# Performance work log

Measured on AMD Instinct MI355X. Metric: run time of the kernel, lower is better.

The kernel has to match this reference:

```python
"""One inference step of a 1-layer hybrid streaming encoder (chunk-causal, CHUNK=64 frames).

Layer: adaLN-modulated RMSNorm -> parallel token mixers on the same normalised input
(A: HGRN2 gated linear recurrence with state expansion; B: chunked attention over own chunk
+ 8 previous chunks with a learned clipped relative-position bias), each branch projected to
D_MODEL, merged by per-channel sigmoid gates from the input, one output projection, gated residual;
then adaLN-modulated RMSNorm -> SwiGLU FFN, gated residual. Final RMSNorm.

Inputs:
  x_prompt (BATCH, SEQ, D_MODEL), x_sample (DEC_BATCH, DEC_SEQ, D_MODEL)
  c_prompt (BATCH, D_MODEL), c_sample (DEC_BATCH, D_MODEL)
  state_hgrn (DEPTH, DEC_BATCH, H_A, DK_A, DV_A)            recurrent matrix state of mixer A
  cache_k, cache_v (DEPTH, DEC_BATCH, min(WINDOW, PAST_LEN), H_B, DH_B)  newest rows of mixer B
  weights (leading DEPTH axis), norm_final (D_MODEL,)
Returns the tuple
  (y_prompt (BATCH, SEQ, D_MODEL),
   y_sample (DEC_BATCH, DEC_SEQ, D_MODEL),
   state_hgrn_prompt (DEPTH, BATCH, H_A, DK_A, DV_A),
   cache_k_prompt, cache_v_prompt (DEPTH, BATCH, min(WINDOW, SEQ), H_B, DH_B),
   state_hgrn_sample (DEPTH, DEC_BATCH, H_A, DK_A, DV_A),
   cache_k_sample, cache_v_sample (DEPTH, DEC_BATCH, DEC_SEQ, H_B, DH_B))
"""
import jax, jax.numpy as jnp
from jax import lax
import numpy as np

D_MODEL = 1024
BATCH = 2
SEQ = 16384
DEPTH = 1
DEC_BATCH = 32
DEC_SEQ = 64
PAST_LEN = 2048

CHUNK = 64
H_A = 4
DK_A = 128
DV_A = 128
K_A = H_A * DK_A
V_A = H_A * DV_A
H_B = 8
DH_B = 64
W_B = H_B * DH_B
N_PAST_CHUNKS = 8
WINDOW = N_PAST_CHUNKS * CHUNK
REL_CLIP = 128
NUM_REL = CHUNK + REL_CLIP
D_FF = -(-8 * D_MODEL // (3 * 256)) * 256
SPLIT_SIZES = [K_A, K_A, V_A, V_A, W_B, W_B, W_B, D_MODEL, D_MODEL]
IN_COLS = int(sum(SPLIT_SIZES))
EPS = 1e-6
NEG = -1e30


def rmsnorm(x, g):
    xf = x.astype(jnp.float32)
    y = xf * lax.rsqrt(jnp.mean(xf * xf, axis=-1, keepdims=True) + EPS) * g.astype(jnp.float32)
    return y.astype(x.dtype)


def hgrn2_recurrence(q, logf, k, v, s0):
    b, l = q.shape[:2]
    c = CHUNK if l % CHUNK == 0 else l
    n = l // c

    def to_chunks(t):
        return t.reshape(b, n, c, *t.shape[2:]).swapaxes(0, 1)

    tri = jnp.tril(jnp.ones((c, c), dtype=bool))

    def step(s, inp):
        qc, lfc, kc, vc = inp
        cum = jnp.cumsum(lfc, axis=1)
        tot = cum[:, -1]
        ref = cum[:, c // 2][:, None]
        a = jnp.einsum('bthk,bshk->bhts', qc * jnp.exp(cum - ref), kc * jnp.exp(ref - cum))
        a = jnp.where(tri, a, 0.0)
        o = (jnp.einsum('bhts,bshv->bthv', a, vc)
             + jnp.einsum('bthk,bhkv->bthv', qc * jnp.exp(cum), s))
        s_new = (jnp.exp(tot)[..., None] * s
                 + jnp.einsum('bshk,bshv->bhkv', kc * jnp.exp(tot[:, None] - cum), vc))
        return s_new, o

    s_fin, o = lax.scan(step, s0, (to_chunks(q), to_chunks(logf), to_chunks(k), to_chunks(v)))
    o = o.swapaxes(0, 1).reshape(b, l, *o.shape[3:])
    return o, s_fin


def band_attention(q, k, v, q_pos, k_pos, rel_bias):
    s = jnp.einsum('bqhd,bkhd->bhqk', q, k).astype(jnp.float32) * (DH_B ** -0.5)
    dist = q_pos[:, None] - k_pos[None, :]
    bias = rel_bias.astype(jnp.float32)[:, jnp.clip(dist, -(CHUNK - 1), REL_CLIP) + (CHUNK - 1)]
    qc = (q_pos // CHUNK)[:, None]
    kc = (k_pos // CHUNK)[None, :]
    mask = (k_pos[None, :] >= 0) & (kc <= qc) & (qc - kc <= N_PAST_CHUNKS)
    s = jnp.where(mask[None, None], s + bias[None], NEG)
    p = jax.nn.softmax(s, axis=-1).astype(v.dtype)
    return jnp.einsum('bhqk,bkhd->bqhd', p, v)


def prompt_band_attention(q, k, v, rel_bias):
    b, l, h, d = q.shape
    n = l // CHUNK
    pad = ((0, 0), (WINDOW, 0), (0, 0), (0, 0))
    kp = jnp.pad(k, pad)
    vp = jnp.pad(v, pad)

    def one_chunk(i):
        start = i * CHUNK
        qc = lax.dynamic_slice_in_dim(q, start, CHUNK, axis=1)
        kc = lax.dynamic_slice_in_dim(kp, start, WINDOW + CHUNK, axis=1)
        vc = lax.dynamic_slice_in_dim(vp, start, WINDOW + CHUNK, axis=1)
        q_pos = start + jnp.arange(CHUNK, dtype=jnp.int32)
        k_pos = start - WINDOW + jnp.arange(WINDOW + CHUNK, dtype=jnp.int32)
        return band_attention(qc, kc, vc, q_pos, k_pos, rel_bias)

    o = lax.map(one_chunk, jnp.arange(n, dtype=jnp.int32))
    return o.swapaxes(0, 1).reshape(b, l, h, d)


def mixer(h, lb, w_in, hgrn_out_norm, w_branch_a, rel_bias, w_branch_b, w_out, s0, kv_cache):
    b, l, _ = h.shape
    p = h @ w_in
    qa, fa, ia, ga, qb, kb, vb, gate_a, gate_b = jnp.split(
        p, list(np.cumsum(SPLIT_SIZES)[:-1]), axis=-1)
    f = lb + (1.0 - lb) * jax.nn.sigmoid(fa.astype(jnp.float32))
    logf = jnp.log(f).reshape(b, l, H_A, DK_A)
    k_a = (1.0 - f).reshape(b, l, H_A, DK_A)
    q_a = jax.nn.silu(qa.astype(jnp.float32)).reshape(b, l, H_A, DK_A)
    v_a = ia.astype(jnp.float32).reshape(b, l, H_A, DV_A)
    o_a, s_fin = hgrn2_recurrence(q_a, logf, k_a, v_a, s0.astype(jnp.float32))
    o_a = o_a * lax.rsqrt(jnp.mean(o_a * o_a, axis=-1, keepdims=True) + EPS)
    o_a = (o_a.reshape(b, l, V_A) * hgrn_out_norm.astype(jnp.float32)).astype(h.dtype)
    y_a = (o_a * jax.nn.silu(ga)) @ w_branch_a
    q_b = qb.reshape(b, l, H_B, DH_B)
    k_b = kb.reshape(b, l, H_B, DH_B)
    v_b = vb.reshape(b, l, H_B, DH_B)
    if kv_cache is None:
        o_b = prompt_band_attention(q_b, k_b, v_b, rel_bias)
        keep = min(WINDOW, l)
        k_rows, v_rows = k_b[:, l - keep:], v_b[:, l - keep:]
    else:
        ck, cv = kv_cache
        w = ck.shape[1]
        q_pos = PAST_LEN + jnp.arange(l, dtype=jnp.int32)
        k_pos = jnp.concatenate([PAST_LEN - w + jnp.arange(w, dtype=jnp.int32), q_pos])
        o_b = band_attention(q_b, jnp.concatenate([ck, k_b], axis=1),
                             jnp.concatenate([cv, v_b], axis=1), q_pos, k_pos, rel_bias)
        k_rows, v_rows = k_b, v_b
    y_b = o_b.reshape(b, l, W_B) @ w_branch_b
    y = (jax.nn.sigmoid(gate_a) * y_a + jax.nn.sigmoid(gate_b) * y_b) @ w_out
    return y, s_fin.astype(h.dtype), k_rows, v_rows


def trunk(x, c, states, caches_k, caches_v, w_ada, b_ada, norm_mix, w_in, hgrn_lb_logits,
          hgrn_out_norm, w_branch_a, rel_bias, w_branch_b, w_out, norm_ffn, w_ffn_in,
          w_ffn_out, norm_final):
    b = x.shape[0]
    lb_all = jnp.cumsum(jax.nn.softmax(hgrn_lb_logits.astype(jnp.float32), axis=0), axis=0)
    new_s, new_k, new_v = [], [], []
    for layer in range(DEPTH):
        mod = jax.nn.silu(c) @ w_ada[layer] + b_ada[layer]
        sh1, sc1, g1, sh2, sc2, g2 = jnp.split(mod[:, None, :], 6, axis=-1)
        h = rmsnorm(x, norm_mix[layer]) * (1.0 + sc1) + sh1
        if states is None:
            s0 = jnp.zeros((b, H_A, DK_A, DV_A), jnp.float32)
            kv = None
        else:
            s0 = states[layer]
            kv = (caches_k[layer], caches_v[layer])
        y, s_fin, k_rows, v_rows = mixer(h, lb_all[layer], w_in[layer], hgrn_out_norm[layer],
                                         w_branch_a[layer], rel_bias[layer], w_branch_b[layer],
                                         w_out[layer], s0, kv)
        x = x + g1 * y
        h = rmsnorm(x, norm_ffn[layer]) * (1.0 + sc2) + sh2
        a, u = jnp.split(h @ w_ffn_in[layer], 2, axis=-1)
        x = x + g2 * ((jax.nn.silu(a) * u) @ w_ffn_out[layer])
        new_s.append(s_fin)
        new_k.append(k_rows)
        new_v.append(v_rows)
    return rmsnorm(x, norm_final), jnp.stack(new_s), jnp.stack(new_k), jnp.stack(new_v)


def setup_inputs(seed: int = 0) -> dict:
    key = jax.random.key(seed)
    ks = jax.random.split(key, 24)
    f32 = jnp.float32

    def nrm(k, shape, scale=1.0):
        return jax.random.normal(k, shape, f32) * scale

    cache_rows = min(WINDOW, PAST_LEN)
    return {
        'x_prompt': nrm(ks[0], (BATCH, SEQ, D_MODEL)),
        'x_sample': nrm(ks[1], (DEC_BATCH, DEC_SEQ, D_MODEL)),
        'c_prompt': nrm(ks[2], (BATCH, D_MODEL)),
        'c_sample': nrm(ks[3], (DEC_BATCH, D_MODEL)),
        'state_hgrn': nrm(ks[4], (DEPTH, DEC_BATCH, H_A, DK_A, DV_A), 0.5),
        'cache_k': nrm(ks[5], (DEPTH, DEC_BATCH, cache_rows, H_B, DH_B)),
        'cache_v': nrm(ks[6], (DEPTH, DEC_BATCH, cache_rows, H_B, DH_B)),
        'w_ada': nrm(ks[7], (DEPTH, D_MODEL, 6 * D_MODEL), 0.5 * D_MODEL ** -0.5),
        'b_ada': nrm(ks[8], (DEPTH, 6 * D_MODEL), 0.02),
        'norm_mix': 1.0 + nrm(ks[9], (DEPTH, D_MODEL), 0.05),
        'w_in': nrm(ks[10], (DEPTH, D_MODEL, IN_COLS), D_MODEL ** -0.5),
        'hgrn_lb_logits': nrm(ks[11], (DEPTH + 1, K_A), 0.1),
        'hgrn_out_norm': 1.0 + nrm(ks[12], (DEPTH, V_A), 0.05),
        'w_branch_a': nrm(ks[13], (DEPTH, V_A, D_MODEL), V_A ** -0.5),
        'rel_bias': nrm(ks[14], (DEPTH, H_B, NUM_REL), 0.5),
        'w_branch_b': nrm(ks[15], (DEPTH, W_B, D_MODEL), W_B ** -0.5),
        'w_out': nrm(ks[16], (DEPTH, D_MODEL, D_MODEL), D_MODEL ** -0.5),
        'norm_ffn': 1.0 + nrm(ks[17], (DEPTH, D_MODEL), 0.05),
        'w_ffn_in': nrm(ks[18], (DEPTH, D_MODEL, 2 * D_FF), D_MODEL ** -0.5),
        'w_ffn_out': nrm(ks[19], (DEPTH, D_FF, D_MODEL), D_FF ** -0.5),
        'norm_final': 1.0 + nrm(ks[20], (D_MODEL,), 0.05),
    }


def reference(x_prompt, x_sample, c_prompt, c_sample, state_hgrn, cache_k, cache_v, w_ada, b_ada,
              norm_mix, w_in, hgrn_lb_logits, hgrn_out_norm, w_branch_a, rel_bias, w_branch_b,
              w_out, norm_ffn, w_ffn_in, w_ffn_out, norm_final):
    y_prompt, s_p, k_p, v_p = trunk(x_prompt, c_prompt, None, None, None, w_ada, b_ada, norm_mix,
                                    w_in, hgrn_lb_logits, hgrn_out_norm, w_branch_a, rel_bias,
                                    w_branch_b, w_out, norm_ffn, w_ffn_in, w_ffn_out, norm_final)
    y_sample, s_s, k_s, v_s = trunk(x_sample, c_sample, state_hgrn, cache_k, cache_v, w_ada, b_ada,
                                    norm_mix, w_in, hgrn_lb_logits, hgrn_out_norm, w_branch_a,
                                    rel_bias, w_branch_b, w_out, norm_ffn, w_ffn_in, w_ffn_out,
                                    norm_final)
    return (y_prompt, y_sample, s_p, k_p, v_p, s_s, k_s, v_s)
```

## Files before the change

### kernel.hip

```cpp
#include <hip/hip_runtime.h>
#include <hip/hip_cooperative_groups.h>
#include <cstdio>
#include <cstdint>
namespace cg = cooperative_groups;
#ifndef PROBE_DUP
#define PROBE_DUP 0
#endif

#define DI __device__ __forceinline__
#define LAS __attribute__((address_space(3)))
typedef unsigned short bf16_t;
typedef short bf16x8 __attribute__((ext_vector_type(8)));
typedef float f32x4 __attribute__((ext_vector_type(4)));
typedef float f32x2 __attribute__((ext_vector_type(2)));
typedef float f32x16 __attribute__((ext_vector_type(16)));
typedef unsigned u32x4 __attribute__((ext_vector_type(4)));
typedef unsigned u32x2 __attribute__((ext_vector_type(2)));
typedef __bf16 bf2_t __attribute__((ext_vector_type(2)));

constexpr int D = 1024, TP = 32768, TS = 2048, T = TP + TS, NCH = T / 64, NBATCH = 34;
constexpr int INC = 5632, FF = 2816;
constexpr float EPS = 1e-6f, LOG2E = 1.4426950408889634f;
constexpr size_t OFF_Y = 0, OFF_SP = (size_t)T * D, OFF_KP = OFF_SP + 131072, OFF_VP = OFF_KP + 524288, OFF_SS = OFF_VP + 524288,
                 OFF_KS = OFF_SS + 2097152, OFF_VS = OFF_KS + 1048576, OUT_TOTAL = OFF_VS + 1048576;
// ... 318 lines not shown
#pragma unroll
                for (int bj = 0; bj < 2; ++bj) { f32x4 v0 = acc[ai][bj][m][0], v1 = acc[ai][bj][m][1]; const u32x4 g = b[m][bj];
                    v0[0] *= bflo(g[0]); v0[1] *= bfhi(g[0]); v0[2] *= bflo(g[1]); v0[3] *= bfhi(g[1]);
                    v1[0] *= bflo(g[2]); v1[1] *= bfhi(g[2]); v1[2] *= bflo(g[3]); v1[3] *= bfhi(g[3]);
                    *(u32x4*)(Mo + base + (size_t)(ai * 128 + m * 16) * 1024 + bj * 128) = pack_row8(v0, v1); }
            __builtin_amdgcn_sched_barrier(0); }
    }
};

template <bool BASE_BF16> struct EpiRes {
    static constexpr bool PERM = true, MIDK = false;
    const float *xp, *xs; const bf16_t* xb; bf16_t* xo; const float* gmod;
    DI void operator()(Acc& acc, const Unit& u, int wr, int wc, int fr, int fq) const {
        { const int t_ = fresh_tid(); fr = t_ & 15; fq = (t_ >> 4) & 3; }
        const int colb = u.pn * 256 + wc * 32 + 8 * fq;
#pragma unroll
        for (int ai = 0; ai < 2; ++ai) { const int r0 = u.pm * 256 + ai * 128 + wr * 64 + fr;
            const float* g = gmod + (size_t)batch_of(r0) * 6144 + colb;
            f32x4 gv[2][2];
#pragma unroll
            for (int bj = 0; bj < 2; ++bj) { gv[bj][0] = *(const f32x4*)(g + bj * 128); gv[bj][1] = *(const f32x4*)(g + bj * 128 + 4); }
            bf16_t* orow = xo + (size_t)r0 * D + colb;
            if constexpr (BASE_BF16) {
                const bf16_t* xr = xb + (size_t)r0 * D + colb; u32x4 xv[4][2];
#pragma unroll
                for (int m = 0; m < 4; ++m)
#pragma unroll
                    for (int bj = 0; bj < 2; ++bj) xv[m][bj] = *(const u32x4*)(xr + (size_t)m * 16 * D + bj * 128);
#pragma unroll
                for (int m = 0; m < 4; ++m)
#pragma unroll
                    for (int bj = 0; bj < 2; ++bj) { const u32x4 x = xv[m][bj]; const f32x4 a0 = acc[ai][bj][m][0] * gv[bj][0], a1 = acc[ai][bj][m][1] * gv[bj][1];
                        f32x4 v0 = {bflo(x[0]) + a0[0], bfhi(x[0]) + a0[1], bflo(x[1]) + a0[2], bfhi(x[1]) + a0[3]}, v1 = {bflo(x[2]) + a1[0], bfhi(x[2]) + a1[1], bflo(x[3]) + a1[2], bfhi(x[3]) + a1[3]};
                        *(u32x4*)(orow + (size_t)m * 16 * D + bj * 128) = pack_row8(v0, v1); }
            } else {
                const float* xr = (r0 < TP ? xp + (size_t)r0 * D : xs + (size_t)(r0 - TP) * D) + colb; f32x4 xv[4][2][2];
#pragma unroll
                for (int m = 0; m < 4; ++m)
#pragma unroll
                    for (int bj = 0; bj < 2; ++bj) { xv[m][bj][0] = *(const f32x4*)(xr + (size_t)m * 16 * D + bj * 128); xv[m][bj][1] = *(const f32x4*)(xr + (size_t)m * 16 * D + bj * 128 + 4); }
#pragma unroll
                for (int m = 0; m < 4; ++m)
#pragma unroll
                    for (int bj = 0; bj < 2; ++bj) *(u32x4*)(orow + (size_t)m * 16 * D + bj * 128) = pack_row8(xv[m][bj][0] + gv[bj][0] * acc[ai][bj][m][0], xv[m][bj][1] + gv[bj][1] * acc[ai][bj][m][1]);
            }
            __builtin_amdgcn_sched_barrier(0); }
    }
};

struct EpiPart {
    static constexpr bool PERM = false, MIDK = false;
    float* part; int row0;
    DI void operator()(Acc& acc, const Unit& u, int wr, int wc, int fr, int fq) const {
        { const int t_ = fresh_tid(); fr = t_ & 15; fq = (t_ >> 4) & 3; }
#pragma unroll
        for (int ai = 0; ai < 2; ++ai)
#pragma unroll
            for (int m = 0; m < 4; ++m) { float* prow = part + (size_t)(u.pm * 256 + ai * 128 + wr * 64 + m * 16 + fr - row0) * D + u.pn * 256 + wc * 32 + 4 * fq;
#pragma unroll
                for (int bj = 0; bj < 2; ++bj)
#pragma unroll
                    for (int n = 0; n < 2; ++n) *(f32x4*)(prow + bj * 128 + n * 16) = acc[ai][bj][m][n];
                __builtin_amdgcn_sched_barrier(0); }
    }
};

struct EpiFfnIn {
    static constexpr bool PERM = true, MIDK = false;
    bf16_t* HID;
    DI void operator()(Acc& acc, const Unit& u, int wr, int wc, int fr, int fq) const {
        { const int t_ = fresh_tid(); fr = t_ & 15; fq = (t_ >> 4) & 3; }
        bf16_t* base = HID + (size_t)(u.pm * 256 + wr * 64 + fr) * FF + u.pn * 128 + wc * 32 + 8 * fq;
#pragma unroll
        for (int ai = 0; ai < 2; ++ai)
#pragma unroll
            for (int m = 0; m < 4; ++m) { f32x4 v0, v1;
#pragma unroll
                for (int j = 0; j < 4; ++j) { v0[j] = silu(acc[ai][0][m][0][j]) * acc[ai][1][m][0][j]; v1[j] = silu(acc[ai][0][m][1][j]) * acc[ai][1][m][1][j]; }
                *(u32x4*)(base + (size_t)(ai * 128 + m * 16) * FF) = pack_row8(v0, v1); __builtin_amdgcn_sched_barrier(0); }
    }
};

DI void transpose_item(const float* W, int N, bf16_t* WT, int pitch, int koff, int k0, int n0, int drow0, LAS float* scr, int lane) {
#pragma unroll 8
    for (int i = 0; i < 32; ++i) { const int kk = 2 * i + (lane >> 5); scr[kk * 33 + (lane & 31)] = W[(size_t)(k0 + kk) * N + n0 + (lane & 31)]; }
    asm volatile("s_waitcnt lgkmcnt(0)" ::: "memory");
    const int c = lane & 7;
#pragma unroll
    for (int j = 0; j < 4; ++j) { const int n = (lane >> 3) + 8 * j; const LAS float* s = scr + (8 * c) * 33 + n;
        u32x4 o; o.x = pk2(s[0 * 33], s[1 * 33]); o.y = pk2(s[2 * 33], s[3 * 33]); o.z = pk2(s[4 * 33], s[5 * 33]); o.w = pk2(s[6 * 33], s[7 * 33]);
        *(u32x4*)(WT + (size_t)(drow0 + n) * pitch + koff + k0 + 8 * c) = o; }
    asm volatile("s_waitcnt lgkmcnt(0)" ::: "memory");
}
DI void phase_prep(const Params& p, LAS unsigned char* lds) {
    const int tid = fresh_tid(), lane = tid & 63, wave = __builtin_amdgcn_readfirstlane(tid >> 6);
    LAS float* scr = (LAS float*)(lds + wave * 16384);
    const int gw = blockIdx.x * 8 + wave, NGW = gridDim.x * 8;
    unsigned char* ws = p.ws;
    constexpr int I_ADA = 16 * 192, I_IN = 16 * 176, I_A = 8 * 32, I_O = 16 * 32, I_FI = 16 * 176, I_FO = 44 * 32;
    constexpr int NIT = I_ADA + I_IN + 2 * I_A + I_O + I_FI + I_FO;
    for (int it = gw; it < NIT; it += NGW) {
        int r = it;
        if (r < I_ADA) { const int kb = r / 192, nb = r % 192; transpose_item(p.w_ada, 6144, (bf16_t*)(ws + WS_WADA), 1024, 0, 64 * kb, 32 * nb, 32 * nb, scr, lane); continue; } r -= I_ADA;
        if (r < I_IN) { const int kb = r / 176, nb = r % 176, n0 = 32 * nb; int dr = n0;
            if (n0 >= 3584) { const int j = n0 < 4608 ? n0 - 3584 : n0 - 4608; dr = 3584 + 256 * (j >> 7) + (j & 127) + (n0 < 4608 ? 0 : 128); }
            transpose_item(p.w_in, INC, (bf16_t*)(ws + WS_WIN), 1024, 0, 64 * kb, n0, dr, scr, lane); continue; } r -= I_IN;
        if (r < I_A) { const int kb = r / 32, nb = r % 32; transpose_item(p.w_a, 1024, (bf16_t*)(ws + WS_WAB), 1024, 0, 64 * kb, 32 * nb, 32 * nb, scr, lane); continue; } r -= I_A;
        if (r < I_A) { const int kb = r / 32, nb = r % 32; transpose_item(p.w_b, 1024, (bf16_t*)(ws + WS_WAB), 1024, 512, 64 * kb, 32 * nb, 32 * nb, scr, lane); continue; } r -= I_A;
        if (r < I_O) { const int kb = r / 32, nb = r % 32; transpose_item(p.w_out, 1024, (bf16_t*)(ws + WS_WO), 1024, 0, 64 * kb, 32 * nb, 32 * nb, scr, lane); continue; } r -= I_O;
        if (r < I_FI) { const int kb = r / 176, nb = r % 176; const int n0 = 32 * nb; const int j0 = n0 < FF ? n0 : n0 - FF;
            transpose_item(p.w_ffn_in, INC, (bf16_t*)(ws + WS_WFI), 1024, 0, 64 * kb, n0, 256 * (j0 >> 7) + (j0 & 127) + (n0 < FF ? 0 : 128), scr, lane); continue; } r -= I_FI;
        { const int kb = r / 32, nb = r % 32; transpose_item(p.w_ffn_out, 1024, (bf16_t*)(ws + WS_WFO), FF, 0, 64 * kb, 32 * nb, 32 * nb, scr, lane); }
    }
    bf16_t* SC = (bf16_t*)(ws + WS_SC);
    for (int i = blockIdx.x * 512 + tid; i < 256 * 1024 / 2; i += gridDim.x * 512) { const int row = (2 * i) >> 10, col = (2 * i) & 1023; float a = 0.f, b = 0.f;
        if (row < NBATCH) { const float* c = row < 2 ? p.c_prompt + row * D : p.c_sample + (row - 2) * D; a = silu(c[col]); b = silu(c[col + 1]); }
        ((unsigned*)SC)[i] = pk2(a, b); }
}

DI float wave_sum(float v) {
#pragma unroll
    for (int o = 1; o < 64; o <<= 1) v += __shfl_xor(v, o);
    return v;
}
DI void phase_norm_mod(const float* xp, const float* xs, const float* nw, const float* mod, int sh_off, int sc_off, bf16_t* H) {
    const int tid = fresh_tid(), lane = tid & 63, wave = __builtin_amdgcn_readfirstlane(tid >> 6);
    const int gw = blockIdx.x * 8 + wave, NGW = gridDim.x * 8;
    for (int r = gw; r < T; r += NGW) {
        const float* xr = r < TP ? xp + (size_t)r * D : xs + (size_t)(r - TP) * D; const float* mb = mod + (size_t)batch_of(r) * 6144;
        f32x4 v[4]; float s = 0.f;
#pragma unroll
        for (int j = 0; j < 4; ++j) { v[j] = *(const f32x4*)(xr + 4 * lane + 256 * j); s += (v[j][0] * v[j][0] + v[j][1] * v[j][1]) + (v[j][2] * v[j][2] + v[j][3] * v[j][3]); }
        const float rstd = __builtin_amdgcn_rsqf(wave_sum(s) * (1.f / D) + EPS);
#pragma unroll
        for (int j = 0; j < 4; ++j) { const int col = 4 * lane + 256 * j; const f32x4 w = *(const f32x4*)(nw + col), sc = *(const f32x4*)(mb + sc_off + col), sh = *(const f32x4*)(mb + sh_off + col);
            const f32x4 h = v[j] * rstd * w * (sc + 1.f) + sh; u32x2 o; o.x = pk2(h[0], h[1]); o.y = pk2(h[2], h[3]);
            *(u32x2*)(H + (size_t)r * D + col) = o; }
    }
}
DI void phase_norm_mod_b(const bf16_t* xb, const float* nw, const float* mod, int sh_off, int sc_off, bf16_t* H, int r_lo = 0, int r_hi = T, int b_lo = 0) {
    const int tid = fresh_tid(), lane = tid & 63, wave = __builtin_amdgcn_readfirstlane(tid >> 6);
    const int gw = ((int)blockIdx.x - b_lo) * 8 + wave, NGW = ((int)gridDim.x - b_lo) * 8;
    for (int r = r_lo + gw; r < r_hi; r += NGW) {
        const bf16_t* xr = xb + (size_t)r * D; const float* mb = mod + (size_t)batch_of(r) * 6144;
        float v[2][8]; float s = 0.f;
#pragma unroll
        for (int j = 0; j < 2; ++j) { const u32x4 x = *(const u32x4*)(xr + 8 * lane + 512 * j);
#pragma unroll
            for (int i = 0; i < 4; ++i) { v[j][2 * i] = bflo(x[i]); v[j][2 * i + 1] = bfhi(x[i]); s += v[j][2 * i] * v[j][2 * i] + v[j][2 * i + 1] * v[j][2 * i + 1]; } }
        const float rstd = __builtin_amdgcn_rsqf(wave_sum(s) * (1.f / D) + EPS);
#pragma unroll
        for (int j = 0; j < 2; ++j) { const int col = 8 * lane + 512 * j; f32x4 h[2];
#pragma unroll
            for (int q = 0; q < 2; ++q) { const f32x4 w = *(const f32x4*)(nw + col + 4 * q), sc = *(const f32x4*)(mb + sc_off + col + 4 * q), sh = *(const f32x4*)(mb + sh_off + col + 4 * q);
                const f32x4 x = {v[j][4 * q], v[j][4 * q + 1], v[j][4 * q + 2], v[j][4 * q + 3]}; h[q] = x * rstd * w * (sc + 1.f) + sh; }
            *(u32x4*)(H + (size_t)r * D + col) = pack_row8(h[0], h[1]); }
    }
}
DI void phase_final_norm(const bf16_t* xb, float* y, const float* nw, int r_lo = 0, int r_hi = T, int b_lo = 0) {
    const int tid = fresh_tid(), lane = tid & 63, wave = __builtin_amdgcn_readfirstlane(tid >> 6);
    const int gw = ((int)blockIdx.x - b_lo) * 8 + wave, NGW = ((int)gridDim.x - b_lo) * 8;
    for (int r = r_lo + gw; r < r_hi; r += NGW) { const bf16_t* xr = xb + (size_t)r * D; float* yr = y + (size_t)r * D;
        float v[2][8]; float s = 0.f;
#pragma unroll
        for (int j = 0; j < 2; ++j) { const u32x4 x = *(const u32x4*)(xr + 8 * lane + 512 * j);
#pragma unroll
            for (int i = 0; i < 4; ++i) { v[j][2 * i] = bflo(x[i]); v[j][2 * i + 1] = bfhi(x[i]); s += v[j][2 * i] * v[j][2 * i] + v[j][2 * i + 1] * v[j][2 * i + 1]; } }
// ... 31 lines not shown
    for (int st = 0; st < 2; ++st) { f32x16 kd;
#pragma unroll
        for (int r = 0; r < 16; ++r) { const size_t idx = (size_t)(c * 64 + 32 * st + crow(r, hf)) * 512 + kcol; kd[r] = bf2f((short)KA[idx]) * __expf(tot - CUM[idx]); }
        kdf[st][0] = pack8(kd, 0); kdf[st][1] = pack8(kd, 1); }
    const bf16x8 id0 = ident_frag(0, l31, hf), id1 = ident_frag(1, l31, hf);
#pragma unroll
    for (int vtl = 0; vtl < 2; ++vtl) { const int vt = 2 * vh + vtl; f32x16 dacc = zero16();
#pragma unroll
        for (int st = 0; st < 2; ++st) { const bf16_t* vp = VA + (size_t)(c * 64 + 32 * st + l31) * 512 + h * 128 + 32 * vt + 8 * hf;
            f32x16 vx = zero16(); vx = MFMA32(*(const bf16x8*)vp, id0, vx); vx = MFMA32(*(const bf16x8*)(vp + 16), id1, vx);
            dacc = MFMA32(kdf[st][0], pack8(vx, 0), dacc); dacc = MFMA32(kdf[st][1], pack8(vx, 1), dacc); }
        bf16_t* up = U + ((size_t)(c * 4 + h) * 128 + 32 * vt + l31) * 128 + 32 * kt + 4 * hf;
#pragma unroll
        for (int g = 0; g < 4; ++g) { u32x2 o; o.x = pk2(dacc[4 * g], dacc[4 * g + 1]); o.y = pk2(dacc[4 * g + 2], dacc[4 * g + 3]); *(u32x2*)(up + 8 * g) = o; }
    }
}

DI void scan_prompt_item(const Params& p, int item, int lane) {
    const int bh = item >> 5, vq = item & 31, b = bh >> 2, h = bh & 3, kg = lane & 31, vv = lane >> 5;
    const float* __restrict__ DEC = (const float*)(p.ws + WS_DEC); const bf16_t* __restrict__ U = (const bf16_t*)(p.ws + WS_U); bf16_t* __restrict__ SST = (bf16_t*)(p.ws + WS_SST);
    f32x4 S0 = {0.f, 0.f, 0.f, 0.f}, S1 = {0.f, 0.f, 0.f, 0.f};
    const int v0 = 4 * vq + vv, v1 = v0 + 2;
#pragma unroll 16
    for (int n = 0; n < 256; ++n) { const int c = b * 256 + n;
        const f32x4 d = *(const f32x4*)(DEC + (size_t)c * 512 + h * 128 + 4 * kg);
        const size_t o0 = ((size_t)(c * 4 + h) * 128 + v0) * 128 + 4 * kg, o1 = ((size_t)(c * 4 + h) * 128 + v1) * 128 + 4 * kg;
        const u32x2 u0 = *(const u32x2*)(U + o0), u1 = *(const u32x2*)(U + o1);
        u32x2 s; s.x = pk2(S0[0], S0[1]); s.y = pk2(S0[2], S0[3]); *(u32x2*)(SST + o0) = s;
        s.x = pk2(S1[0], S1[1]); s.y = pk2(S1[2], S1[3]); *(u32x2*)(SST + o1) = s;
        S0[0] = d[0] * S0[0] + bflo(u0.x); S0[1] = d[1] * S0[1] + bfhi(u0.x); S0[2] = d[2] * S0[2] + bflo(u0.y); S0[3] = d[3] * S0[3] + bfhi(u0.y);
        S1[0] = d[0] * S1[0] + bflo(u1.x); S1[1] = d[1] * S1[1] + bfhi(u1.x); S1[2] = d[2] * S1[2] + bflo(u1.y); S1[3] = d[3] * S1[3] + bfhi(u1.y);
    }
    float* sp = p.out + OFF_SP + ((size_t)bh * 128 + 4 * kg) * 128;
#pragma unroll
    for (int i = 0; i < 4; ++i) { sp[(size_t)i * 128 + v0] = S0[i]; sp[(size_t)i * 128 + v1] = S1[i]; }
}
DI void scan_sample_item(const Params& p, int item, int lane) {
    const int bh = item >> 5, vq = item & 31, bs = bh >> 2, h = bh & 3, kg = lane & 31, vv = lane >> 5, c = 512 + bs;
    const float* DEC = (const float*)(p.ws + WS_DEC); const bf16_t* U = (const bf16_t*)(p.ws + WS_U); bf16_t* SST = (bf16_t*)(p.ws + WS_SST);
    const f32x4 d = *(const f32x4*)(DEC + (size_t)c * 512 + h * 128 + 4 * kg);
    const float* s0 = p.state + ((size_t)bh * 128 + 4 * kg) * 128; float* so = p.out + OFF_SS + ((size_t)bh * 128 + 4 * kg) * 128;
#pragma unroll
    for (int e = 0; e < 2; ++e) { const int v = 4 * vq + 2 * e + vv; const size_t o = ((size_t)(c * 4 + h) * 128 + v) * 128 + 4 * kg;
        const u32x2 u = *(const u32x2*)(U + o); f32x4 S;
#pragma unroll
        for (int i = 0; i < 4; ++i) S[i] = s0[(size_t)i * 128 + v];
        u32x2 s; s.x = pk2(S[0], S[1]); s.y = pk2(S[2], S[3]); *(u32x2*)(SST + o) = s;
        so[v] = d[0] * S[0] + bflo(u.x); so[128 + v] = d[1] * S[1] + bfhi(u.x); so[256 + v] = d[2] * S[2] + bflo(u.y); so[384 + v] = d[3] * S[3] + bfhi(u.y); }
}

DI void attn_item(const Params& p, int item, int lane, const LAS float* biasl, bf16_t* obase = nullptr, int opitch = 1024) {
    const int c = item >> 4, h = (item >> 1) & 7, qh = item & 1, l31 = lane & 31, hf = lane >> 5;
    bf16_t* qptr = (bf16_t*)(p.ws + WS_QOB) + (size_t)(c * 64 + qh * 32 + l31) * 1024 + 512 + h * 64;
    const bf16_t* KB = (const bf16_t*)(p.ws + WS_KB); const bf16_t* VB = (const bf16_t*)(p.ws + WS_VB);
    bf16x8 qf[4];
#pragma unroll
    for (int ks = 0; ks < 4; ++ks) qf[ks] = *(const bf16x8*)(qptr + 16 * ks + 8 * hf);
    const bf16x8 id0 = ident_frag(0, l31, hf), id1 = ident_frag(1, l31, hf);
    const LAS float* bl = biasl + h * 192;
    f32x16 OT0 = zero16(), OT1 = zero16(); float mrun = -1e30f, lsum = 0.f;
    int ntile, ncache, db0; size_t krow_first;
    if (c < 512) { const int n = c & 255, j0 = n < 8 ? n : 8; ntile = 2 * (j0 + 1); ncache = 0; db0 = 64 * j0 + 32 * qh; krow_first = (size_t)(c - j0) * 64; }
    else { ntile = 18; ncache = 16; db0 = 512 + 32 * qh; krow_first = (size_t)c * 64 - 512; }
    const int bs = c - 512;
    u32x4 nk[4], nv[4], nk2[4], nv2[4];
#define ATT_LOAD(i_) do { if ((i_) < ncache) { \
            const float* kp_ = p.cache_k + ((size_t)(bs * 512 + 32 * (i_) + l31) * 8 + h) * 64 + 8 * hf; const float* vp_ = p.cache_v + ((size_t)(bs * 512 + 32 * (i_) + l31) * 8 + h) * 64 + 8 * hf; \
            _Pragma("unroll") for (int ks = 0; ks < 4; ++ks) { nk[ks] = *(const u32x4*)(kp_ + 16 * ks); nk2[ks] = *(const u32x4*)(kp_ + 16 * ks + 4); nv[ks] = *(const u32x4*)(vp_ + 16 * ks); nv2[ks] = *(const u32x4*)(vp_ + 16 * ks + 4); } \
        } else { const size_t ro_ = (krow_first + 32 * (i_) + l31) * 512 + h * 64 + 8 * hf; \
            _Pragma("unroll") for (int ks = 0; ks < 4; ++ks) { nk[ks] = *(const u32x4*)(KB + ro_ + 16 * ks); nv[ks] = *(const u32x4*)(VB + ro_ + 16 * ks); } } } while (0)
    ATT_LOAD(0);
    for (int i = 0; i < ntile; ++i) {
        bf16x8 kf[4], vf[2][2];
        if (i < ncache) {
#pragma unroll
            for (int ks = 0; ks < 4; ++ks) { u32x4 w; const f32x4 a = __builtin_bit_cast(f32x4, nk[ks]), b = __builtin_bit_cast(f32x4, nk2[ks]), e = __builtin_bit_cast(f32x4, nv[ks]), f = __builtin_bit_cast(f32x4, nv2[ks]);
                w.x = pk2(a[0], a[1]); w.y = pk2(a[2], a[3]); w.z = pk2(b[0], b[1]); w.w = pk2(b[2], b[3]); kf[ks] = __builtin_bit_cast(bf16x8, w);
                w.x = pk2(e[0], e[1]); w.y = pk2(e[2], e[3]); w.z = pk2(f[0], f[1]); w.w = pk2(f[2], f[3]); vf[ks >> 1][ks & 1] = __builtin_bit_cast(bf16x8, w); }
        } else {
#pragma unroll
            for (int ks = 0; ks < 4; ++ks) { kf[ks] = __builtin_bit_cast(bf16x8, nk[ks]); vf[ks >> 1][ks & 1] = __builtin_bit_cast(bf16x8, nv[ks]); }
        }
        if (i + 1 < ntile) ATT_LOAD(i + 1);
        f32x16 st = zero16();
#pragma unroll
        for (int ks = 0; ks < 4; ++ks) st = MFMA32(kf[ks], qf[ks], st);
        const int dbase = db0 - 32 * i + l31; float mt = -1e30f;
        if (db0 - 32 * i - 31 >= 128) { const float bc = bl[191];
#pragma unroll
            for (int r = 0; r < 16; ++r) { const float s = st[r] * (0.125f * LOG2E) + bc; st[r] = s; mt = fmaxf(mt, s); }
        } else {
#pragma unroll
            for (int r = 0; r < 16; ++r) { int dist = dbase - crow(r, hf); dist = dist > 128 ? 128 : dist; const float s = st[r] * (0.125f * LOG2E) + bl[dist + 63]; st[r] = s; mt = fmaxf(mt, s); }
        }
        mt = fmaxf(mt, __shfl_xor(mt, 32));
        const float mnew = fmaxf(mrun, mt), alpha = __builtin_amdgcn_exp2f(mrun - mnew); mrun = mnew;
        float ps = 0.f;
#pragma unroll
        for (int r = 0; r < 16; ++r) { st[r] = __builtin_amdgcn_exp2f(st[r] - mnew); ps += st[r]; }
        lsum = lsum * alpha + ps;
#pragma unroll
        for (int r = 0; r < 16; ++r) { OT0[r] *= alpha; OT1[r] *= alpha; }
        const bf16x8 pf0 = pack8(st, 0), pf1 = pack8(st, 1);
        { f32x16 vx = zero16(); vx = MFMA32(vf[0][0], id0, vx); vx = MFMA32(vf[0][1], id1, vx); OT0 = MFMA32(pack8(vx, 0), pf0, OT0); OT0 = MFMA32(pack8(vx, 1), pf1, OT0); }
        { f32x16 vx = zero16(); vx = MFMA32(vf[1][0], id0, vx); vx = MFMA32(vf[1][1], id1, vx); OT1 = MFMA32(pack8(vx, 0), pf0, OT1); OT1 = MFMA32(pack8(vx, 1), pf1, OT1); }
    }
    lsum += __shfl_xor(lsum, 32); const float inv = 1.f / lsum;
    if (obase) qptr = obase + (size_t)(c * 64 + qh * 32 + l31) * opitch + h * 64;
#pragma unroll
    for (int g = 0; g < 4; ++g) { u32x2 o; o.x = pk2(OT0[4 * g] * inv, OT0[4 * g + 1] * inv); o.y = pk2(OT0[4 * g + 2] * inv, OT0[4 * g + 3] * inv); *(u32x2*)(qptr + 8 * g + 4 * hf) = o;
        o.x = pk2(OT1[4 * g] * inv, OT1[4 * g + 1] * inv); o.y = pk2(OT1[4 * g + 2] * inv, OT1[4 * g + 3] * inv); *(u32x2*)(qptr + 32 + 8 * g + 4 * hf) = o; }
}

DI void hgrn_out_item(const Params& p, int item, int lane, bf16_t* obase = nullptr) {
    const int c = item >> 3, h = (item >> 1) & 3, tt = item & 1, l31 = lane & 31, hf = lane >> 5;
    const float* CUM = (const float*)(p.ws + WS_CUM); const bf16_t* KA = (const bf16_t*)(p.ws + WS_KA); const bf16_t* VA = (const bf16_t*)(p.ws + WS_VA);
    const bf16_t* GA = (const bf16_t*)(p.ws + WS_GA); const bf16_t* SST = (const bf16_t*)(p.ws + WS_SST);
    const int trow = c * 64 + 32 * tt + l31;
    bf16_t* qap = (bf16_t*)(p.ws + WS_QOB) + (size_t)trow * 1024 + h * 128;
    const float* cumt = CUM + (size_t)trow * 512 + h * 128; const float* refp = CUM + (size_t)(c * 64 + 32) * 512 + h * 128;
    bf16x8 qd1[8], qd2[8];
#pragma unroll
    for (int ks = 0; ks < 8; ++ks) { const int k0 = 16 * ks + 8 * hf; const bf16x8 q8 = *(const bf16x8*)(qap + k0);
        const f32x4 c0 = *(const f32x4*)(cumt + k0), c1 = *(const f32x4*)(cumt + k0 + 4), r0 = *(const f32x4*)(refp + k0), r1 = *(const f32x4*)(refp + k0 + 4);
        float a[8], b[8];
#pragma unroll
        for (int j = 0; j < 8; ++j) { const float q = bf2f(q8[j]), cu = j < 4 ? c0[j & 3] : c1[j & 3], rf = j < 4 ? r0[j & 3] : r1[j & 3]; a[j] = q * __expf(cu - rf); b[j] = q * __expf(cu); }
        qd1[ks] = pack8f(a); qd2[ks] = pack8f(b); }
    f32x16 OT[4];
#pragma unroll
    for (int vt = 0; vt < 4; ++vt) OT[vt] = zero16();
    const bf16_t* sp = SST + ((size_t)(c * 4 + h) * 128 + l31) * 128 + 8 * hf;
#pragma unroll
    for (int vt = 0; vt < 4; ++vt)
#pragma unroll
        for (int ks = 0; ks < 8; ++ks) OT[vt] = MFMA32(*(const bf16x8*)(sp + (size_t)vt * 32 * 128 + 16 * ks), qd2[ks], OT[vt]);
    const bf16x8 id0 = ident_frag(0, l31, hf), id1 = ident_frag(1, l31, hf);
    for (int st = 0; st <= tt; ++st) {
        const int srow = c * 64 + 32 * st + l31; const bf16_t* kap = KA + (size_t)srow * 512 + h * 128; const float* cums = CUM + (size_t)srow * 512 + h * 128;
        f32x16 X = zero16();
#pragma unroll
        for (int ks = 0; ks < 8; ++ks) { const int k0 = 16 * ks + 8 * hf; const bf16x8 k8 = *(const bf16x8*)(kap + k0);
            const f32x4 c0 = *(const f32x4*)(cums + k0), c1 = *(const f32x4*)(cums + k0 + 4), r0 = *(const f32x4*)(refp + k0), r1 = *(const f32x4*)(refp + k0 + 4);
            float a[8];
#pragma unroll
            for (int j = 0; j < 8; ++j) { const float cu = j < 4 ? c0[j & 3] : c1[j & 3], rf = j < 4 ? r0[j & 3] : r1[j & 3]; a[j] = bf2f(k8[j]) * __expf(rf - cu); }
            X = MFMA32(pack8f(a), qd1[ks], X); }
        if (st == tt) {
#pragma unroll
            for (int r = 0; r < 16; ++r) if (crow(r, hf) > l31) X[r] = 0.f; }
        const bf16x8 xf0 = pack8(X, 0), xf1 = pack8(X, 1);
        const bf16_t* vp = VA + (size_t)srow * 512 + h * 128 + 8 * hf;
#pragma unroll
        for (int vt = 0; vt < 4; ++vt) { f32x16 vx = zero16(); vx = MFMA32(*(const bf16x8*)(vp + 32 * vt), id0, vx); vx = MFMA32(*(const bf16x8*)(vp + 32 * vt + 16), id1, vx);
            OT[vt] = MFMA32(pack8(vx, 0), xf0, OT[vt]); OT[vt] = MFMA32(pack8(vx, 1), xf1, OT[vt]); }
    }
    float ss = 0.f;
#pragma unroll
    for (int vt = 0; vt < 4; ++vt)
#pragma unroll
        for (int r = 0; r < 16; ++r) ss += OT[vt][r] * OT[vt][r];
    ss += __shfl_xor(ss, 32);
    const float rstd = __builtin_amdgcn_rsqf(ss * (1.f / 128.f) + EPS);
    const bf16_t* gap = GA + (size_t)trow * 512 + h * 128; const float* onp = p.out_norm + h * 128;
    if (obase) qap = obase + (size_t)trow * 512 + h * 128;
#pragma unroll
    for (int vt = 0; vt < 4; ++vt)
#pragma unroll
        for (int g = 0; g < 4; ++g) { const int v0 = 32 * vt + 8 * g + 4 * hf; const f32x4 on = *(const f32x4*)(onp + v0); const u32x2 ga = *(const u32x2*)(gap + v0);
            u32x2 o; o.x = pk2(OT[vt][4 * g] * rstd * on[0] * bflo(ga.x), OT[vt][4 * g + 1] * rstd * on[1] * bfhi(ga.x));
            o.y = pk2(OT[vt][4 * g + 2] * rstd * on[2] * bflo(ga.y), OT[vt][4 * g + 3] * rstd * on[3] * bfhi(ga.y)); *(u32x2*)(qap + v0) = o; }
}


#define XB_TMO      128
#define XB_XCNT(j)  (256  + 64 * (j))
#define XB_XSUB(j)  (1280 + 64 * (j))
#define XB_XGEN(j)  (2304 + 64 * (j))
#define XB_TOP      3328
#define XB_TOPGEN   3392
#define XCD_BAR_WORDS 3456
#define XB_SPIN_CAP (1u << 18)
DI unsigned xb_ld(unsigned* p)              { return __hip_atomic_load(p, __ATOMIC_RELAXED, __HIP_MEMORY_SCOPE_AGENT); }
DI unsigned xb_add(unsigned* p, unsigned v) { return __hip_atomic_fetch_add(p, v, __ATOMIC_RELAXED, __HIP_MEMORY_SCOPE_AGENT); }
DI unsigned xb_xcc_id() { return (unsigned)__builtin_amdgcn_s_getreg((3 << 11) | 20) & 0xFu; }
#define XB_SPIN(cond, bar) do { unsigned _sp = 0; while (cond) { __builtin_amdgcn_s_sleep(1); \
    if ((++_sp & 255u) == 0u) { if (xb_ld(&(bar)[XB_TMO])) break; if (_sp > XB_SPIN_CAP) { atomicAdd(&(bar)[XB_TMO], 1u); break; } } } } while (0)
struct XcdBarrier { unsigned* bar; unsigned x; volatile LAS unsigned* st; };
DI XcdBarrier xcd_barrier_post(unsigned* bar, volatile LAS unsigned* st) {
    XcdBarrier b; b.bar = bar; b.x = xb_xcc_id(); b.st = st;
    if (threadIdx.x == 0) (void)xb_add(&bar[XB_XCNT(b.x)], 1u);
    return b;
}
DI void xcd_barrier_complete(unsigned* bar, unsigned x, unsigned& nloc, unsigned& nx) {
    const unsigned G = gridDim.x * gridDim.y * gridDim.z;
    unsigned sum, cnt, mine, sp = 0u;
    for (;;) {
        sum = 0u; cnt = 0u; mine = 0u;
#pragma unroll
        for (unsigned j = 0; j < 16; ++j) { const unsigned c = xb_ld(&bar[XB_XCNT(j)]); sum += c; cnt += (c > 0u) ? 1u : 0u; mine = (j == x) ? c : mine; }
        if (sum == G) break;
        __builtin_amdgcn_s_sleep(1);
        if ((++sp & 255u) == 0u) { if (xb_ld(&bar[XB_TMO])) break; if (sp > XB_SPIN_CAP) { atomicAdd(&bar[XB_TMO], 1u); break; } }
    }
    nloc = mine > 0u ? mine : 1u; nx = cnt > 0u ? cnt : 1u;
}
DI void xcd_barrier(const XcdBarrier& b) {
    asm volatile("s_waitcnt vmcnt(0)" ::: "memory");
    __syncthreads();
    if (threadIdx.x == 0) {
        unsigned* bar = b.bar;
        __builtin_amdgcn_s_waitcnt(0);
        unsigned nloc = b.st[0], nx = b.st[1];
        if (nloc == 0u) { xcd_barrier_complete(bar, b.x, nloc, nx); b.st[0] = nloc; b.st[1] = nx; }
        const unsigned old = xb_add(&bar[XB_XSUB(b.x)], 1u);
        const unsigned gen = old / nloc;
        if (old + 1u == (gen + 1u) * nloc) {
            __builtin_amdgcn_fence(__ATOMIC_RELEASE, "agent");
            asm volatile("s_waitcnt vmcnt(0)" ::: "memory");
            const unsigned og = xb_add(&bar[XB_TOP], 1u);
            const unsigned tg = og / nx;
            if (og + 1u == (tg + 1u) * nx) xb_add(&bar[XB_TOPGEN], 1u);
            else XB_SPIN(xb_ld(&bar[XB_TOPGEN]) == tg, bar);
            __builtin_amdgcn_fence(__ATOMIC_ACQUIRE, "agent");
            xb_add(&bar[XB_XGEN(b.x)], 1u);
            asm volatile("s_waitcnt vmcnt(0)" ::: "memory");
        } else {
            XB_SPIN(xb_ld(&bar[XB_XGEN(b.x)]) == gen, bar);
            __builtin_amdgcn_fence(__ATOMIC_ACQUIRE, "agent");
            asm volatile("s_waitcnt vmcnt(0)" ::: "memory");
        }
    }
    __syncthreads();
}

__global__ void __launch_bounds__(512, 2) fwd_megakernel(Params p) {
    extern __shared__ __attribute__((aligned(16))) unsigned char lds_raw[];
    LAS unsigned char* lds = (LAS unsigned char*)lds_raw;
    cg::grid_group grid = cg::this_grid();
    const int G = gridDim.x, bx = blockIdx.x;
    volatile LAS unsigned* bst = (volatile LAS unsigned*)(lds + LDS_ST_OFF);
    if (threadIdx.x < 2) bst[threadIdx.x] = 0u;
    __syncthreads();
    const XcdBarrier xbar = xcd_barrier_post((unsigned*)(p.ws + WS_BAR), bst);
#define GRID_BAR() xcd_barrier(xbar)
    unsigned char* ws = p.ws;
    float* MOD = (float*)(ws + WS_MOD); bf16_t* H = (bf16_t*)(ws + WS_H);

    phase_prep(p, lds);
    grid.sync();
    { pg8::Gemm g{(const bf16_t*)(ws + WS_SC), (const bf16_t*)(ws + WS_WADA), 256, 6144, 1024}; pg8::StaticOrder S; S.init(256, 6144, G, bx);
      EpiMod E{MOD, p.b_ada}; pg8::gemm_phase<EpiMod, pg8::StaticOrder, true, true>(lds, g, S, E); }
    GRID_BAR();
    phase_norm_mod(p.x_prompt, p.x_sample, p.norm_mix, MOD, 0, 1024, H);
#if PROBE_DUP == 1
    GRID_BAR(); phase_norm_mod(p.x_prompt, p.x_sample, p.norm_mix, MOD, 0, 1024, H);
#endif
#if PROBE_DUP == 10
    GRID_BAR(); GRID_BAR(); GRID_BAR(); GRID_BAR(); GRID_BAR(); GRID_BAR(); GRID_BAR(); GRID_BAR(); GRID_BAR(); GRID_BAR();
#endif
    GRID_BAR();
    { pg8::Gemm g{H, (const bf16_t*)(ws + WS_WIN), T, INC, 1024}; pg8::StaticOrder S; S.init(T, INC, G, bx);
      EpiIn E{(bf16_t*)(ws + WS_QOB), (bf16_t*)(ws + WS_KA), (bf16_t*)(ws + WS_VA), (bf16_t*)(ws + WS_GA), (bf16_t*)(ws + WS_KB), (bf16_t*)(ws + WS_VB),
              (bf16_t*)(p.out), (bf16_t*)(p.out) + (size_t)T * 1024, (float*)(ws + WS_CUM), (float*)(ws + WS_DEC), p.lb_logits, p.out};
      pg8::gemm_phase<EpiIn, pg8::StaticOrder, true, true>(lds, g, S, E);
#if PROBE_DUP == 2
      GRID_BAR(); pg8::gemm_phase<EpiIn, pg8::StaticOrder, true, true>(lds, g, S, E);
#endif
    }
    GRID_BAR();
    { const int tid = fresh_tid(), lane = tid & 63, wave = __builtin_amdgcn_readfirstlane(tid >> 6);
      for (int it = wave * G + bx; it < NCH * 32; it += 8 * G) hgrn_u_item(p, it, lane);
#if PROBE_DUP == 3
      for (int it = wave * G + bx; it < NCH * 32; it += 8 * G) hgrn_u_item(p, it, lane);
#endif
    }
    GRID_BAR();
    {
        const int tid = fresh_tid(), lane = tid & 63, wave = __builtin_amdgcn_readfirstlane(tid >> 6);
        LAS float* biasl = (LAS float*)lds;
        for (int i = tid; i < 8 * 192; i += 512) biasl[i] = p.rel_bias[i] * LOG2E;
        __syncthreads();
#if PROBE_DUP == 4
        if (wave != 0) { const int gw = (wave - 1) * G + bx, NGW = 7 * G; for (int it = gw; it < NCH * 16; it += NGW) attn_item(p, it, lane, biasl, (bf16_t*)(ws + WS_SST), 512); }
        GRID_BAR();
#endif
#if PROBE_DUP == 41
        if (wave == 0) { for (int it = bx; it < 256; it += G) scan_prompt_item(p, it, lane); }
        GRID_BAR();
#endif
        if (wave == 0) { for (int it = bx; it < 256; it += G) scan_prompt_item(p, it, lane); }
        else {
            const int gw = (wave - 1) * G + bx, NGW = 7 * G;
            for (int it = gw; it < 4096; it += NGW) scan_sample_item(p, it, lane);
            for (int it = gw; it < NCH * 16; it += NGW) attn_item(p, it, lane, biasl);
        }
    }
    GRID_BAR();
    { const int tid = fresh_tid(), lane = tid & 63, wave = __builtin_amdgcn_readfirstlane(tid >> 6);
#if PROBE_DUP == 5
      for (int it = wave * G + bx; it < NCH * 8; it += 8 * G) hgrn_out_item(p, it, lane, (bf16_t*)(ws + WS_U));
      GRID_BAR();
#endif
      for (int it = wave * G + bx; it < NCH * 8; it += 8 * G) hgrn_out_item(p, it, lane); }
    GRID_BAR();
    { pg8::Gemm g{(const bf16_t*)(ws + WS_QOB), (const bf16_t*)(ws + WS_WAB), T, 1024, 1024}; pg8::StaticOrder S; S.init(T, 1024, G, bx);
      EpiMerge E{(const bf16_t*)(p.out), (const bf16_t*)(p.out) + (size_t)T * 1024, (bf16_t*)(ws + WS_M)};
      pg8::gemm_phase<EpiMerge, pg8::StaticOrder, true, true>(lds, g, S, E); }
    GRID_BAR();
    const bool split_ps = G >= 64;
    { pg8::Gemm g{(const bf16_t*)(ws + WS_M), (const bf16_t*)(ws + WS_WO), T, 1024, 1024}; EpiRes<false> E{p.x_prompt, p.x_sample, nullptr, (bf16_t*)(ws + WS_X1B), MOD + 2048};
      if (split_ps) {
        { pg8::StaticOrder S; S.init(TP, 1024, G, bx); pg8::gemm_phase<EpiRes<false>, pg8::StaticOrder, true, true>(lds, g, S, E); }
        GRID_BAR();
        if (bx < 32) { pg8::StaticOrder S; S.init(TS, 1024, 32, bx, TP / 256); pg8::gemm_phase<EpiRes<false>, pg8::StaticOrder, true, true>(lds, g, S, E); }
        else phase_norm_mod_b((const bf16_t*)(ws + WS_X1B), p.norm_ffn, MOD, 3072, 4096, H, 0, TP, 32);
        GRID_BAR();
        phase_norm_mod_b((const bf16_t*)(ws + WS_X1B), p.norm_ffn, MOD, 3072, 4096, H, TP, T, 0);
      } else {
        pg8::StaticOrder S; S.init(T, 1024, G, bx); pg8::gemm_phase<EpiRes<false>, pg8::StaticOrder, true, true>(lds, g, S, E);
        GRID_BAR();
        phase_norm_mod_b((const bf16_t*)(ws + WS_X1B), p.norm_ffn, MOD, 3072, 4096, H);
      } }
    GRID_BAR();
    { pg8::Gemm g{H, (const bf16_t*)(ws + WS_WFI), T, INC, 1024}; pg8::StaticOrder S; S.init(T, INC, G, bx);
      EpiFfnIn E{(bf16_t*)(ws + WS_HID)}; pg8::gemm_phase<EpiFfnIn, pg8::StaticOrder, true, true>(lds, g, S, E);
#if PROBE_DUP == 9
      GRID_BAR(); pg8::gemm_phase<EpiFfnIn, pg8::StaticOrder, true, true>(lds, g, S, E);
#endif
    }
    GRID_BAR();
    { pg8::Gemm g{(const bf16_t*)(ws + WS_HID), (const bf16_t*)(ws + WS_WFO), T, 1024, FF}; EpiRes<true> E{nullptr, nullptr, (const bf16_t*)(ws + WS_X1B), (bf16_t*)(ws + WS_X2B), MOD + 5120};
      if (split_ps) {
        { pg8::StaticOrder S; S.init(TP, 1024, G, bx); pg8::gemm_phase<EpiRes<true>, pg8::StaticOrder, true, true>(lds, g, S, E); }
        GRID_BAR();
        float* PART = (float*)(ws + WS_CUM + 20 * MiB);
        if (bx < 64) { const int ks = bx >> 5; pg8::Gemm gs{(const bf16_t*)(ws + WS_HID) + ks * (FF / 2), (const bf16_t*)(ws + WS_WFO) + ks * (FF / 2), T, 1024, FF / 2, FF};
            pg8::StaticOrder S; S.init(TS, 1024, 32, bx & 31, TP / 256); EpiPart EP{PART + (size_t)ks * TS * D, TP}; pg8::gemm_phase<EpiPart, pg8::StaticOrder, true, true>(lds, gs, S, EP); }
        else phase_final_norm((const bf16_t*)(ws + WS_X2B), p.out, p.norm_final, 0, TP, 64);
        GRID_BAR();
        phase_final_norm_parts((const bf16_t*)(ws + WS_X1B), PART, PART + (size_t)TS * D, MOD + 5120, p.out, p.norm_final);
      } else {
        pg8::StaticOrder S; S.init(T, 1024, G, bx); pg8::gemm_phase<EpiRes<true>, pg8::StaticOrder, true, true>(lds, g, S, E);
        GRID_BAR();
        phase_final_norm((const bf16_t*)(ws + WS_X2B), p.out, p.norm_final);
      } }
}

extern "C" void kernel_launch(void* const* d_in, const int* in_sizes, int n_in, void* d_out, int out_size, void* d_ws, size_t ws_size, hipStream_t stream) {
    static int grid = 0;
    if (grid == 0) {
        if (n_in != 21 || (size_t)out_size != OUT_TOTAL || ws_size < WS_END) { fprintf(stderr, "kernel_launch: unexpected sizes n_in %d out %d ws %zu\n", n_in, out_size, ws_size); grid = -1; return; }
        int dev = 0, cus = 0, per = 0;
        (void)hipGetDevice(&dev); (void)hipDeviceGetAttribute(&cus, hipDeviceAttributeMultiprocessorCount, dev);
        (void)hipFuncSetAttribute((const void*)fwd_megakernel, hipFuncAttributeMaxDynamicSharedMemorySize, LDS_BYTES);
        (void)hipOccupancyMaxActiveBlocksPerMultiprocessor(&per, (const void*)fwd_megakernel, 512, LDS_BYTES);
        if (per < 1) per = 1;
        grid = cus * per; fprintf(stderr, "kernel_launch: grid %d (cus %d x %d)\n", grid, cus, per);
    }
    if (grid < 0) return;
    if (hipMemsetAsync((char*)d_ws + WS_BAR, 0, BAR_BYTES, stream) != hipSuccess) { fprintf(stderr, "kernel_launch: memset failed\n"); return; }
    Params p{};
    const float** f = (const float**)&p;
    for (int i = 0; i < 21; ++i) f[i] = (const float*)d_in[i];
    p.out = (float*)d_out; p.ws = (unsigned char*)d_ws;
    void* args[] = {&p};
    hipError_t e = hipLaunchCooperativeKernel((const void*)fwd_megakernel, dim3(grid), dim3(512), args, LDS_BYTES, stream);
    if (e != hipSuccess) fprintf(stderr, "cooperative launch failed: %s (grid %d)\n", hipGetErrorString(e), grid);
}
```

Baseline: 1.840 ms.

## Remap GEMM tile order and attention items by XCD to improve L2 locality

Each block gets a per-XCD slot index from an atomic counter. When blocks are spread evenly across 8 XCDs, it builds a virtual block id so that consecutive GEMM tiles in the static order land on the same XCD and share its L2. Attention work items are also split by XCD, so each XCD handles a contiguous range of chunks plus a share of the sample chunks, which keeps the K/V window reads in the local L2. The change also fully unrolls the weight-transpose load loop and adds a compiler memory barrier after the attention prefetch. It adds an extra atomic and a uniformity check, and falls back to the old mapping when the layout is not uniform.

```diff
diff --git a/kernel.hip b/kernel.hip
--- a/kernel.hip
+++ b/kernel.hip
@@ -424,7 +424,7 @@
 };
 
 DI void transpose_item(const float* W, int N, bf16_t* WT, int pitch, int koff, int k0, int n0, int drow0, LAS float* scr, int lane) {
-#pragma unroll 8
+#pragma unroll
     for (int i = 0; i < 32; ++i) { const int kk = 2 * i + (lane >> 5); scr[kk * 33 + (lane & 31)] = W[(size_t)(k0 + kk) * N + n0 + (lane & 31)]; }
     asm volatile("s_waitcnt lgkmcnt(0)" ::: "memory");
     const int c = lane & 7;
@@ -622,6 +622,7 @@
             for (int ks = 0; ks < 4; ++ks) { kf[ks] = __builtin_bit_cast(bf16x8, nk[ks]); vf[ks >> 1][ks & 1] = __builtin_bit_cast(bf16x8, nv[ks]); }
         }
         if (i + 1 < ntile) ATT_LOAD(i + 1);
+        asm volatile("" ::: "memory");
         f32x16 st = zero16();
 #pragma unroll
         for (int ks = 0; ks < 4; ++ks) st = MFMA32(kf[ks], qf[ks], st);
@@ -783,6 +784,7 @@
     if (threadIdx.x < 2) bst[threadIdx.x] = 0u;
     __syncthreads();
     const XcdBarrier xbar = xcd_barrier_post((unsigned*)(p.ws + WS_BAR), bst);
+    if (threadIdx.x == 0) bst[2] = xb_add((unsigned*)(p.ws + WS_BAR) + 3712 + xbar.x, 1u);
 #define GRID_BAR() xcd_barrier(xbar)
     unsigned char* ws = p.ws;
     float* MOD = (float*)(ws + WS_MOD); bf16_t* H = (bf16_t*)(ws + WS_H);
@@ -792,6 +794,12 @@
     { pg8::Gemm g{(const bf16_t*)(ws + WS_SC), (const bf16_t*)(ws + WS_WADA), 256, 6144, 1024}; pg8::StaticOrder S; S.init(256, 6144, G, bx);
       EpiMod E{MOD, p.b_ada}; pg8::gemm_phase<EpiMod, pg8::StaticOrder, true, true>(lds, g, S, E); }
     GRID_BAR();
+    int cv = bx;
+    { unsigned* barw = (unsigned*)(p.ws + WS_BAR); bool uni = (G & 7) == 0;
+#pragma unroll
+      for (int j = 0; j < 16; ++j) { const unsigned c = xb_ld(&barw[XB_XCNT(j)]); uni = uni && (j < 8 ? c == (unsigned)(G >> 3) : c == 0u); }
+      if (uni) cv = (int)xbar.x + 8 * (int)bst[2];
+      cv = __builtin_amdgcn_readfirstlane(cv); }
     phase_norm_mod(p.x_prompt, p.x_sample, p.norm_mix, MOD, 0, 1024, H);
 #if PROBE_DUP == 1
     GRID_BAR(); phase_norm_mod(p.x_prompt, p.x_sample, p.norm_mix, MOD, 0, 1024, H);
@@ -800,7 +808,7 @@
     GRID_BAR(); GRID_BAR(); GRID_BAR(); GRID_BAR(); GRID_BAR(); GRID_BAR(); GRID_BAR(); GRID_BAR(); GRID_BAR(); GRID_BAR();
 #endif
     GRID_BAR();
-    { pg8::Gemm g{H, (const bf16_t*)(ws + WS_WIN), T, INC, 1024}; pg8::StaticOrder S; S.init(T, INC, G, bx);
+    { pg8::Gemm g{H, (const bf16_t*)(ws + WS_WIN), T, INC, 1024}; pg8::StaticOrder S; S.init(T, INC, G, cv);
       EpiIn E{(bf16_t*)(ws + WS_QOB), (bf16_t*)(ws + WS_KA), (bf16_t*)(ws + WS_VA), (bf16_t*)(ws + WS_GA), (bf16_t*)(ws + WS_KB), (bf16_t*)(ws + WS_VB),
               (bf16_t*)(p.out), (bf16_t*)(p.out) + (size_t)T * 1024, (float*)(ws + WS_CUM), (float*)(ws + WS_DEC), p.lb_logits, p.out};
       pg8::gemm_phase<EpiIn, pg8::StaticOrder, true, true>(lds, g, S, E);
@@ -833,7 +841,11 @@
         else {
             const int gw = (wave - 1) * G + bx, NGW = 7 * G;
             for (int it = gw; it < 4096; it += NGW) scan_sample_item(p, it, lane);
-            for (int it = gw; it < NCH * 16; it += NGW) attn_item(p, it, lane, biasl);
+            const int x = (int)xbar.x, ncu = (int)bst[0], nxcc = (int)bst[1], j = (int)bst[2];
+            if (nxcc == 8 && x < 8 && ncu > 0 && j < ncu) {
+                const int nslot = 7 * ncu, slot = (wave - 1) * ncu + j;
+                for (int idx = slot; idx < 68 * 16; idx += nslot) { const int cc = idx >> 4, c = cc < 4 ? 512 + 4 * x + cc : 64 * x + (cc - 4); attn_item(p, c * 16 + (idx & 15), lane, biasl); }
+            } else for (int it = gw; it < NCH * 16; it += NGW) attn_item(p, it, lane, biasl);
         }
     }
     GRID_BAR();
@@ -844,26 +856,26 @@
 #endif
       for (int it = wave * G + bx; it < NCH * 8; it += 8 * G) hgrn_out_item(p, it, lane); }
     GRID_BAR();
-    { pg8::Gemm g{(const bf16_t*)(ws + WS_QOB), (const bf16_t*)(ws + WS_WAB), T, 1024, 1024}; pg8::StaticOrder S; S.init(T, 1024, G, bx);
+    { pg8::Gemm g{(const bf16_t*)(ws + WS_QOB), (const bf16_t*)(ws + WS_WAB), T, 1024, 1024}; pg8::StaticOrder S; S.init(T, 1024, G, cv);
       EpiMerge E{(const bf16_t*)(p.out), (const bf16_t*)(p.out) + (size_t)T * 1024, (bf16_t*)(ws + WS_M)};
       pg8::gemm_phase<EpiMerge, pg8::StaticOrder, true, true>(lds, g, S, E); }
     GRID_BAR();
     const bool split_ps = G >= 64;
     { pg8::Gemm g{(const bf16_t*)(ws + WS_M), (const bf16_t*)(ws + WS_WO), T, 1024, 1024}; EpiRes<false> E{p.x_prompt, p.x_sample, nullptr, (bf16_t*)(ws + WS_X1B), MOD + 2048};
       if (split_ps) {
-        { pg8::StaticOrder S; S.init(TP, 1024, G, bx); pg8::gemm_phase<EpiRes<false>, pg8::StaticOrder, true, true>(lds, g, S, E); }
+        { pg8::StaticOrder S; S.init(TP, 1024, G, cv); pg8::gemm_phase<EpiRes<false>, pg8::StaticOrder, true, true>(lds, g, S, E); }
         GRID_BAR();
         if (bx < 32) { pg8::StaticOrder S; S.init(TS, 1024, 32, bx, TP / 256); pg8::gemm_phase<EpiRes<false>, pg8::StaticOrder, true, true>(lds, g, S, E); }
         else phase_norm_mod_b((const bf16_t*)(ws + WS_X1B), p.norm_ffn, MOD, 3072, 4096, H, 0, TP, 32);
         GRID_BAR();
         phase_norm_mod_b((const bf16_t*)(ws + WS_X1B), p.norm_ffn, MOD, 3072, 4096, H, TP, T, 0);
       } else {
-        pg8::StaticOrder S; S.init(T, 1024, G, bx); pg8::gemm_phase<EpiRes<false>, pg8::StaticOrder, true, true>(lds, g, S, E);
+        pg8::StaticOrder S; S.init(T, 1024, G, cv); pg8::gemm_phase<EpiRes<false>, pg8::StaticOrder, true, true>(lds, g, S, E);
         GRID_BAR();
         phase_norm_mod_b((const bf16_t*)(ws + WS_X1B), p.norm_ffn, MOD, 3072, 4096, H);
       } }
     GRID_BAR();
-    { pg8::Gemm g{H, (const bf16_t*)(ws + WS_WFI), T, INC, 1024}; pg8::StaticOrder S; S.init(T, INC, G, bx);
+    { pg8::Gemm g{H, (const bf16_t*)(ws + WS_WFI), T, INC, 1024}; pg8::StaticOrder S; S.init(T, INC, G, cv);
       EpiFfnIn E{(bf16_t*)(ws + WS_HID)}; pg8::gemm_phase<EpiFfnIn, pg8::StaticOrder, true, true>(lds, g, S, E);
 #if PROBE_DUP == 9
       GRID_BAR(); pg8::gemm_phase<EpiFfnIn, pg8::StaticOrder, true, true>(lds, g, S, E);
@@ -872,7 +884,7 @@
     GRID_BAR();
     { pg8::Gemm g{(const bf16_t*)(ws + WS_HID), (const bf16_t*)(ws + WS_WFO), T, 1024, FF}; EpiRes<true> E{nullptr, nullptr, (const bf16_t*)(ws + WS_X1B), (bf16_t*)(ws + WS_X2B), MOD + 5120};
       if (split_ps) {
-        { pg8::StaticOrder S; S.init(TP, 1024, G, bx); pg8::gemm_phase<EpiRes<true>, pg8::StaticOrder, true, true>(lds, g, S, E); }
+        { pg8::StaticOrder S; S.init(TP, 1024, G, cv); pg8::gemm_phase<EpiRes<true>, pg8::StaticOrder, true, true>(lds, g, S, E); }
         GRID_BAR();
         float* PART = (float*)(ws + WS_CUM + 20 * MiB);
         if (bx < 64) { const int ks = bx >> 5; pg8::Gemm gs{(const bf16_t*)(ws + WS_HID) + ks * (FF / 2), (const bf16_t*)(ws + WS_WFO) + ks * (FF / 2), T, 1024, FF / 2, FF};
@@ -881,7 +893,7 @@
         GRID_BAR();
         phase_final_norm_parts((const bf16_t*)(ws + WS_X1B), PART, PART + (size_t)TS * D, MOD + 5120, p.out, p.norm_final);
       } else {
-        pg8::StaticOrder S; S.init(T, 1024, G, bx); pg8::gemm_phase<EpiRes<true>, pg8::StaticOrder, true, true>(lds, g, S, E);
+        pg8::StaticOrder S; S.init(T, 1024, G, cv); pg8::gemm_phase<EpiRes<true>, pg8::StaticOrder, true, true>(lds, g, S, E);
         GRID_BAR();
         phase_final_norm((const bf16_t*)(ws + WS_X2B), p.out, p.norm_final);
       } }
```

Result: no change. 1.831 ms (-0.5%).
